# Kernel optimization log

Hardware: AMD Instinct MI355X
Metric: run time of the kernel (lower is better)

## Reference

```python
import jax, jax.numpy as jnp
from jax import lax

D_MODEL = 1024
BATCH = 4
SEQ = 8192
DEPTH = 1

N_META = 16
HEAD_DIM = 64
SB_HEADS = D_MODEL // (2 * HEAD_DIM)
RW_HEADS = D_MODEL // (2 * HEAD_DIM)
SB_WIDTH = SB_HEADS * HEAD_DIM
RW_WIDTH = RW_HEADS * HEAD_DIM
DECAY_LORA = 64
AAA_LORA = 64
GATE_LORA = 128
RW_SHIFT_WIDTH = 3 * RW_WIDTH + DECAY_LORA + AAA_LORA + GATE_LORA
P_IN = 3 * SB_WIDTH + RW_SHIFT_WIDTH + 2 * D_MODEL
D_FF = -(-8 * D_MODEL // (3 * 256)) * 256
Q_BLOCK = 128
RMS_EPS = 1e-6
GN_EPS = 64e-5


def rms_norm(x, g):
    xf = x.astype(jnp.float32)
    y = xf * lax.rsqrt(jnp.mean(xf * xf, axis=-1, keepdims=True) + RMS_EPS)
    return (y * g.astype(jnp.float32)).astype(x.dtype)


def token_shift(p, mu):
    prev = jnp.pad(p, ((0, 0), (1, 0), (0, 0)))[:, :-1]
    return p + mu * (prev - p)


def sb_block(q_blk, q_pos, k, v):
    T = k.shape[2]
    z = jnp.einsum('bhqd,bhsd->bhqs', q_blk, k).astype(jnp.float32) * (HEAD_DIM ** -0.5)
    visible = jnp.arange(T)[None, :] < q_pos[:, None]
    neg_log_1m_beta = jnp.where(visible, jax.nn.softplus(z), 0.0)
    between = lax.cumsum(neg_log_1m_beta, axis=3, reverse=True) - neg_log_1m_beta
    weights = jnp.where(visible, jnp.exp(jax.nn.log_sigmoid(z) - between), 0.0)
    return jnp.einsum('bhqs,bhsd->bhqd', weights.astype(v.dtype), v)


def stick_breaking_attention(q, k, v):
    B, T, _ = q.shape
    S = T - N_META
    nb = S // Q_BLOCK
    to_heads = lambda t: t.reshape(B, T, SB_HEADS, HEAD_DIM).transpose(0, 2, 1, 3)
    q, k, v = to_heads(q), to_heads(k), to_heads(v)
    lead = sb_block(q[:, :, :N_META], jnp.arange(N_META), k, v)
    qb = q[:, :, N_META:].reshape(B, SB_HEADS, nb, Q_BLOCK, HEAD_DIM).transpose(2, 0, 1, 3, 4)
    starts = N_META + Q_BLOCK * jnp.arange(nb)
    body = lambda args: sb_block(args[0], args[1] + jnp.arange(Q_BLOCK), k, v)
    out = lax.map(body, (qb, starts))
    out = out.transpose(1, 2, 0, 3, 4).reshape(B, SB_HEADS, S, HEAD_DIM)
    o = jnp.concatenate([lead, out], axis=2)
    return o.transpose(0, 2, 1, 3).reshape(B, T, SB_WIDTH)


def rwkv7_scan(r, decay, k, v, kk, a):
    B, T, H, N = r.shape

    def step(S, inp):
        r_t, w_t, k_t, v_t, kk_t, a_t = inp
        sa = jnp.einsum('bhvk,bhk->bhv', S, -kk_t)
        S = (S * w_t[:, :, None, :] + sa[..., None] * (kk_t * a_t)[:, :, None, :]
             + v_t[..., None] * k_t[:, :, None, :])
        y = jnp.einsum('bhvk,bhk->bhv', S, r_t)
        return S, y

    xs = tuple(jnp.moveaxis(t, 1, 0) for t in (r, decay, k, v, kk, a))
    S0 = jnp.zeros((B, H, N, N), jnp.float32)
    _, ys = lax.scan(step, S0, xs)
    return jnp.moveaxis(ys, 0, 1)


def rwkv7_time_mix(r, k, v, xw, xa, xg, decay_up, decay_base, aaa_up, aaa_base, gate_up,
                   k_k, k_a, r_k, ln_gain, ln_bias):
    B, T, _ = r.shape
    f32 = jnp.float32
    heads = lambda t: t.astype(f32).reshape(B, T, RW_HEADS, HEAD_DIM)
    w_log = -jax.nn.softplus(-(decay_base + jnp.tanh(xw) @ decay_up)) - 0.5
    decay = jnp.exp(-jnp.exp(w_log.astype(f32)))
    a = jax.nn.sigmoid(aaa_base + xa @ aaa_up)
    g = jax.nn.sigmoid(xg) @ gate_up
    kk = heads(k * k_k)
    kk = kk / jnp.maximum(jnp.sqrt(jnp.sum(kk * kk, axis=-1, keepdims=True)), 1e-12)
    k = k * (1.0 + (a - 1.0) * k_a)
    rh, kh, vh, ah = heads(r), heads(k), heads(v), heads(a)
    y = rwkv7_scan(rh, heads(decay), kh, vh, kk, ah)
    mu = jnp.mean(y, axis=-1, keepdims=True)
    var = jnp.mean(jnp.square(y - mu), axis=-1, keepdims=True)
    y = ((y - mu) * lax.rsqrt(var + GN_EPS)).reshape(B, T, RW_WIDTH)
    y = y * ln_gain.astype(f32) + ln_bias.astype(f32)
    bonus = jnp.sum(rh * kh * r_k.astype(f32), axis=-1, keepdims=True) * vh
    y = (y + bonus.reshape(B, T, RW_WIDTH)) * g.astype(f32)
    return y.astype(r.dtype)


def setup_inputs(seed: int = 0) -> dict:
    key = jax.random.key(seed)
    ks = jax.random.split(key, 26)
    nrm = lambda k, shape, s: jax.random.normal(k, shape, jnp.float32) * s
    L = DEPTH
    return {
        'x': nrm(ks[0], (BATCH, SEQ, D_MODEL), 1.0),
        'meta_tokens': nrm(ks[1], (N_META, D_MODEL), 1.0),
        'norm_mix_pre': 1.0 + nrm(ks[2], (L, D_MODEL), 0.05),
        'norm_mix_post': 1.0 + nrm(ks[3], (L, D_MODEL), 0.05),
        'w_in': nrm(ks[4], (L, D_MODEL, P_IN), D_MODEL ** -0.5),
        'rw_shift_mu': jax.random.uniform(ks[5], (L, RW_SHIFT_WIDTH), jnp.float32),
        'rw_decay_up': nrm(ks[6], (L, DECAY_LORA, RW_WIDTH), 0.5 * DECAY_LORA ** -0.5),
        'rw_decay_base': jax.random.uniform(ks[7], (L, RW_WIDTH), jnp.float32, -6.0, -1.0),
        'rw_aaa_up': nrm(ks[8], (L, AAA_LORA, RW_WIDTH), AAA_LORA ** -0.5),
        'rw_aaa_base': nrm(ks[9], (L, RW_WIDTH), 0.1),
        'rw_gate_up': nrm(ks[10], (L, GATE_LORA, RW_WIDTH), GATE_LORA ** -0.5),
        'rw_k_k': 0.85 + nrm(ks[11], (L, RW_WIDTH), 0.1),
        'rw_k_a': 1.0 + nrm(ks[12], (L, RW_WIDTH), 0.1),
        'rw_r_k': nrm(ks[13], (L, RW_HEADS, HEAD_DIM), 0.1),
        'rw_ln_gain': 1.0 + nrm(ks[14], (L, RW_WIDTH), 0.05),
        'rw_ln_bias': nrm(ks[15], (L, RW_WIDTH), 0.02),
        'w_branch_sb': nrm(ks[16], (L, SB_WIDTH, D_MODEL), SB_WIDTH ** -0.5),
        'w_branch_rw': nrm(ks[17], (L, RW_WIDTH, D_MODEL), RW_WIDTH ** -0.5),
        'w_out': nrm(ks[18], (L, D_MODEL, D_MODEL), D_MODEL ** -0.5),
        'norm_ffn_pre': 1.0 + nrm(ks[19], (L, D_MODEL), 0.05),
        'norm_ffn_post': 1.0 + nrm(ks[20], (L, D_MODEL), 0.05),
        'w_ffn_gate': nrm(ks[21], (L, D_MODEL, D_FF), D_MODEL ** -0.5),
        'w_ffn_up': nrm(ks[22], (L, D_MODEL, D_FF), D_MODEL ** -0.5),
        'w_ffn_down': nrm(ks[23], (L, D_FF, D_MODEL), D_FF ** -0.5),
    }


def reference(x, meta_tokens, norm_mix_pre, norm_mix_post, w_in, rw_shift_mu, rw_decay_up,
              rw_decay_base, rw_aaa_up, rw_aaa_base, rw_gate_up, rw_k_k, rw_k_a, rw_r_k,
              rw_ln_gain, rw_ln_bias, w_branch_sb, w_branch_rw, w_out, norm_ffn_pre,
              norm_ffn_post, w_ffn_gate, w_ffn_up, w_ffn_down):
    B = x.shape[0]
    meta = jnp.broadcast_to(meta_tokens[None].astype(x.dtype), (B, N_META, D_MODEL))
    h = jnp.concatenate([meta, x], axis=1)
    cut = [3 * SB_WIDTH, 3 * SB_WIDTH + RW_SHIFT_WIDTH, 3 * SB_WIDTH + RW_SHIFT_WIDTH + D_MODEL]
    rw_cut = [RW_WIDTH, 2 * RW_WIDTH, 3 * RW_WIDTH, 3 * RW_WIDTH + DECAY_LORA,
              3 * RW_WIDTH + DECAY_LORA + AAA_LORA]
    for l in range(DEPTH):
        u = rms_norm(h, norm_mix_pre[l]) @ w_in[l]
        u_sb, u_rw, gate_sb, gate_rw = jnp.split(u, cut, axis=-1)
        sq, sk, sv = jnp.split(u_sb, 3, axis=-1)
        o_sb = stick_breaking_attention(sq, sk, sv)
        u_rw = token_shift(u_rw, rw_shift_mu[l])
        rr, rk, rv, rxw, rxa, rxg = jnp.split(u_rw, rw_cut, axis=-1)
        o_rw = rwkv7_time_mix(rr, rk, rv, rxw, rxa, rxg, rw_decay_up[l], rw_decay_base[l],
                              rw_aaa_up[l], rw_aaa_base[l], rw_gate_up[l], rw_k_k[l], rw_k_a[l],
                              rw_r_k[l], rw_ln_gain[l], rw_ln_bias[l])
        merged = (jax.nn.sigmoid(gate_sb) * (o_sb @ w_branch_sb[l])
                  + jax.nn.sigmoid(gate_rw) * (o_rw @ w_branch_rw[l]))
        h = h + rms_norm(merged @ w_out[l], norm_mix_post[l])
        f = rms_norm(h, norm_ffn_pre[l])
        f = (jax.nn.silu(f @ w_ffn_gate[l]) * (f @ w_ffn_up[l])) @ w_ffn_down[l]
        h = h + rms_norm(f, norm_ffn_post[l])
    return h[:, N_META:]
```

## Files before the change

kernel.hip:

```cpp
#include <hip/hip_runtime.h>
#include <hip/hip_cooperative_groups.h>
#include <cstdio>
#include <cstdint>
#include <type_traits>
namespace cg = cooperative_groups;

#ifndef MULTI_LAUNCH
#define MULTI_LAUNCH 0
#endif

typedef unsigned short bf16_t;
typedef short bf16x8 __attribute__((ext_vector_type(8)));
typedef float f32x4 __attribute__((ext_vector_type(4)));
typedef float f32x2 __attribute__((ext_vector_type(2)));
typedef unsigned u32x2 __attribute__((ext_vector_type(2)));
typedef unsigned u32x4 __attribute__((ext_vector_type(4)));
typedef _Float16 h16x2 __attribute__((ext_vector_type(2)));
typedef _Float16 h16x4 __attribute__((ext_vector_type(4)));
typedef _Float16 h16x8 __attribute__((ext_vector_type(8)));

constexpr int D = 1024, NB = 4, SEQ = 8192, NMETA = 16, T = SEQ + NMETA, TP = 8320, MP = NB * TP, MS = NB * SEQ;
constexpr int PIN = 5376, DFF = 2816, NH = 8, RWS = 1792;
constexpr float RMS_EPS = 1e-6f, GN_EPS = 64e-5f;

// ... 59 lines not shown
#define XB_XCNT(j)  (256  + 64 * (j))
#define XB_XSUB(j)  (1280 + 64 * (j))
#define XB_XGEN(j)  (2304 + 64 * (j))
#define XB_TOP      3328
#define XB_TOPGEN   3392
#define XCD_BAR_WORDS 3456
#define XB_SPIN_CAP (1u << 18)
__device__ __forceinline__ unsigned xb_ld(unsigned* p)              { return __hip_atomic_load(p, __ATOMIC_RELAXED, __HIP_MEMORY_SCOPE_AGENT); }
__device__ __forceinline__ unsigned xb_add(unsigned* p, unsigned v) { return __hip_atomic_fetch_add(p, v, __ATOMIC_RELAXED, __HIP_MEMORY_SCOPE_AGENT); }
__device__ __forceinline__ unsigned xb_xcc_id() { return (unsigned)__builtin_amdgcn_s_getreg((3 << 11) | 20) & 0xFu; }
#define XB_SPIN(cond, bar) do { unsigned _sp = 0; while (cond) { __builtin_amdgcn_s_sleep(1); \
    if ((++_sp & 255u) == 0u) { if (xb_ld(&(bar)[XB_TMO])) break; if (_sp > XB_SPIN_CAP) { atomicAdd(&(bar)[XB_TMO], 1u); break; } } } } while (0)
struct XcdBarrier { unsigned* bar; unsigned x; volatile LAS unsigned* st; };
__device__ __forceinline__ XcdBarrier xcd_barrier_post(unsigned* bar, volatile LAS unsigned* st) {
    XcdBarrier b; b.bar = bar; b.x = xb_xcc_id(); b.st = st;
    if (threadIdx.x == 0) (void)xb_add(&bar[XB_XCNT(b.x)], 1u);
    return b;
}
__device__ __forceinline__ void xcd_barrier_complete(unsigned* bar, unsigned x, unsigned& nloc, unsigned& nx) {
    const unsigned G = gridDim.x * gridDim.y * gridDim.z;
    unsigned sum, cnt, mine, sp = 0u;
    for (;;) {
        sum = 0u; cnt = 0u; mine = 0u;
#pragma unroll
        for (unsigned j = 0; j < 16; ++j) { const unsigned c = xb_ld(&bar[XB_XCNT(j)]); sum += c; cnt += (c > 0u) ? 1u : 0u; mine = (j == x) ? c : mine; }
        if (sum == G) break;
        __builtin_amdgcn_s_sleep(1);
        if ((++sp & 255u) == 0u) { if (xb_ld(&bar[XB_TMO])) break; if (sp > XB_SPIN_CAP) { atomicAdd(&bar[XB_TMO], 1u); break; } }
    }
    nloc = mine > 0u ? mine : 1u; nx = cnt > 0u ? cnt : 1u;
}
__device__ __forceinline__ void xcd_barrier(const XcdBarrier& b) {
    asm volatile("s_waitcnt vmcnt(0)" ::: "memory");
    __syncthreads();
    if (threadIdx.x == 0) {
        unsigned* bar = b.bar;
        __builtin_amdgcn_s_waitcnt(0);
        unsigned nloc = b.st[0], nx = b.st[1];
        if (nloc == 0u) { xcd_barrier_complete(bar, b.x, nloc, nx); b.st[0] = nloc; b.st[1] = nx; }
        const unsigned old = xb_add(&bar[XB_XSUB(b.x)], 1u);
        const unsigned gen = old / nloc;
        if (old + 1u == (gen + 1u) * nloc) {
            __builtin_amdgcn_fence(__ATOMIC_RELEASE, "agent");
            asm volatile("s_waitcnt vmcnt(0)" ::: "memory");
            const unsigned og = xb_add(&bar[XB_TOP], 1u);
            const unsigned tg = og / nx;
            if (og + 1u == (tg + 1u) * nx) xb_add(&bar[XB_TOPGEN], 1u);
            else XB_SPIN(xb_ld(&bar[XB_TOPGEN]) == tg, bar);
            __builtin_amdgcn_fence(__ATOMIC_ACQUIRE, "agent");
            xb_add(&bar[XB_XGEN(b.x)], 1u);
            asm volatile("s_waitcnt vmcnt(0)" ::: "memory");
        } else {
            XB_SPIN(xb_ld(&bar[XB_XGEN(b.x)]) == gen, bar);
            __builtin_amdgcn_fence(__ATOMIC_ACQUIRE, "agent");
            asm volatile("s_waitcnt vmcnt(0)" ::: "memory");
        }
    }
    __syncthreads();
}

constexpr int BM = 256, BK = 64, HALF = 128, HTB = HALF * BK * 2, NXCD = 8, WGM = 8;
__device__ __forceinline__ int lds_byte(int r, int c) { const int st = (r >> 4) * 2 + (c >> 5), rr = r & 15, cc = c & 31, ob = rr * 64 + cc * 2; return st * 1024 + (ob ^ (((ob >> 9) & 1) << 5)); }
__device__ __forceinline__ void stage_rc(int b, int& R, int& C) { const int st = b / 1024, sb = b % 1024, swz = sb ^ (((sb >> 9) & 1) << 5); R = (st >> 1) * 16 + swz / 64; C = (st & 1) * 32 + (swz % 64) / 2; }
struct Unit { int pm, pn; };
struct Sched {
    int nM, nN, nwg, G, c;
    __device__ __forceinline__ bool next(int i, Unit& u) const {
        const long L = (long)i * G + c; if (L >= nwg) return false;
        int wgid = (int)L; { const int q = nwg / NXCD, r = nwg % NXCD, xcd = wgid % NXCD, off = wgid / NXCD; wgid = (xcd < r ? xcd * (q + 1) : r * (q + 1) + (xcd - r) * q) + off; }
        const int nig = WGM * nN, gid = wgid / nig, fm = gid * WGM, gsz = (nM - fm) < WGM ? (nM - fm) : WGM;
        u.pm = fm + ((wgid % nig) % gsz); u.pn = (wgid % nig) / gsz; return true;
    }
};

template <class Epi>
__device__ __forceinline__ void gemm_phase(const bf16_t* __restrict__ Ag, const bf16_t* __restrict__ Btg, const int K, const int nM, const int nN, const Epi& E,
                                           const int G = (int)gridDim.x, const int c = (int)blockIdx.x, const int pn_from = 1 << 30, const int pn_add = 0) {
    LAS unsigned char* lds = (LAS unsigned char*)smem;
    const int tid = threadIdx.x, wid = __builtin_amdgcn_readfirstlane(tid >> 6), lane = tid & 63, wr = wid >> 2, wc = wid & 3, fr = lane & 15, fq = lane >> 4;
    const int nt = K / BK;
    Sched S; S.nM = nM; S.nN = nN; S.nwg = nM * nN; S.G = G; S.c = c;
    unsigned voffA[2], voffB[2];
#pragma unroll
    for (int i = 0; i < 2; ++i) { int R, C; stage_rc(tid * 16 + i * 8192, R, C); voffA[i] = (unsigned)(R * K + C) * 2u; voffB[i] = voffA[i]; }
    const size_t kstep = (size_t)(BK * 2);
    const size_t hstep = (size_t)HALF * K * 2;
    const size_t tstep = 2 * hstep;
    const unsigned ldsw = (unsigned)wid * 1024u;
    const int aoff = lds_byte(wr * 64 + fr, fq * 8), boff = lds_byte(wc * 32 + fr, fq * 8);
#define PG8_SA(b, h) (((b) * 2 + (h)) * HTB)
#define PG8_SB(b, h) ((4 + (b) * 2 + (h)) * HTB)
#define PG8_STAGE(bufoff, gbase, voff) do { _Pragma("unroll") for (int _i = 0; _i < 2; ++_i) \
        __builtin_amdgcn_global_load_lds((const unsigned*)((const char*)(gbase) + (voff)[_i]), (LAS unsigned*)(lds + (bufoff) + ldsw + _i * 8192), 16, 0, 0); } while (0)
#define PG8_LDA(dst, b, h) do { _Pragma("unroll") for (int m = 0; m < 4; ++m) _Pragma("unroll") for (int k = 0; k < 2; ++k) dst[m][k] = *(const LAS bf16x8*)(lds + PG8_SA(b, h) + aoff + m * 2048 + k * 1024); } while (0)
#define PG8_LDB(dst, b, h) do { _Pragma("unroll") for (int n = 0; n < 2; ++n) _Pragma("unroll") for (int k = 0; k < 2; ++k) dst[n][k] = *(const LAS bf16x8*)(lds + PG8_SB(b, h) + boff + n * 2048 + k * 1024); } while (0)
#define PG8_MMA(ai, bj, At, Bt) do { __builtin_amdgcn_s_setprio(1); _Pragma("unroll") for (int m = 0; m < 4; ++m) _Pragma("unroll") for (int n = 0; n < 2; ++n) _Pragma("unroll") for (int k = 0; k < 2; ++k) \
        acc[ai][bj][m][n] = __builtin_amdgcn_mfma_f32_16x16x32_bf16(Bt[n][k], At[m][k], acc[ai][bj][m][n], 0, 0, 0); __builtin_amdgcn_s_setprio(0); } while (0)
#define PG8_WAIT_V(n) asm volatile("s_waitcnt vmcnt(" #n ")" ::: "memory")
#define PG8_WAIT_L(n) asm volatile("s_waitcnt lgkmcnt(" #n ")" ::: "memory")
#define PG8_BAR __builtin_amdgcn_s_barrier()
#define PG8_SCHED __builtin_amdgcn_sched_barrier(0)
    Unit cur, nxt; int ui = 0;
    __syncthreads();
    if (!S.next(0, cur)) return;
    if (cur.pn >= pn_from) cur.pn += pn_add;
    f32x4 acc[2][2][4][2];
#pragma unroll
    for (int a = 0; a < 2; ++a)
#pragma unroll
        for (int b = 0; b < 2; ++b)
#pragma unroll
            for (int m = 0; m < 4; ++m)
#pragma unroll
                for (int n = 0; n < 2; ++n) acc[a][b][m][n] = (f32x4){0.f, 0.f, 0.f, 0.f};
    bf16x8 At[4][2], B0[2][2], B1[2][2];
    const char* cA = (const char*)Ag + (size_t)cur.pm * tstep; const char* cB = (const char*)Btg + (size_t)cur.pn * tstep;
    PG8_STAGE(PG8_SB(0, 0), cB, voffB); PG8_STAGE(PG8_SA(0, 0), cA, voffA); PG8_STAGE(PG8_SB(0, 1), cB + hstep, voffB); PG8_STAGE(PG8_SA(0, 1), cA + hstep, voffA);
    if (wr == 1) PG8_BAR;
    PG8_WAIT_V(4); PG8_BAR;
    PG8_STAGE(PG8_SB(1, 0), cB + kstep, voffB); PG8_STAGE(PG8_SA(1, 0), cA + kstep, voffA); PG8_STAGE(PG8_SB(1, 1), cB + hstep + kstep, voffB);
    PG8_WAIT_V(6); PG8_BAR;
    for (;;) {
        const bool has_next = S.next(ui + 1, nxt);
        if (has_next && nxt.pn >= pn_from) nxt.pn += pn_add;
        const char* nA = has_next ? (const char*)Ag + (size_t)nxt.pm * tstep : cA; const char* nB = has_next ? (const char*)Btg + (size_t)nxt.pn * tstep : cB;
        for (int t = 0; t < nt; t += 2) {
            const bool last = (t == nt - 2);
            const char* a1 = cA + (size_t)(t + 1) * kstep;
            const char* a2 = last ? nA : cA + (size_t)(t + 2) * kstep; const char* b2 = last ? nB : cB + (size_t)(t + 2) * kstep;
            const char* a3 = a2 + kstep; const char* b3 = b2 + kstep;
            PG8_LDB(B0, 0, 0); PG8_SCHED; PG8_LDA(At, 0, 0); PG8_STAGE(PG8_SA(1, 1), a1 + hstep, voffA);
            PG8_WAIT_L(8); PG8_BAR; PG8_WAIT_L(0); PG8_MMA(0, 0, At, B0); PG8_BAR; PG8_SCHED;
            PG8_LDB(B1, 0, 1); PG8_STAGE(PG8_SB(0, 0), b2, voffB);
            PG8_BAR; PG8_WAIT_L(0); PG8_MMA(0, 1, At, B1); PG8_BAR;
            PG8_LDA(At, 0, 1); PG8_STAGE(PG8_SA(0, 0), a2, voffA);
            PG8_BAR; PG8_WAIT_L(0); PG8_MMA(1, 0, At, B0); PG8_BAR; PG8_SCHED;
            PG8_STAGE(PG8_SB(0, 1), b2 + hstep, voffB);
            PG8_WAIT_V(6); PG8_BAR; PG8_MMA(1, 1, At, B1); PG8_BAR;
            PG8_LDB(B0, 1, 0); PG8_SCHED; PG8_LDA(At, 1, 0); PG8_STAGE(PG8_SA(0, 1), a2 + hstep, voffA);
            PG8_WAIT_L(8); PG8_BAR; PG8_WAIT_L(0); PG8_MMA(0, 0, At, B0); PG8_BAR; PG8_SCHED;
            PG8_LDB(B1, 1, 1); PG8_STAGE(PG8_SB(1, 0), b3, voffB);
            PG8_BAR; PG8_WAIT_L(0); PG8_MMA(0, 1, At, B1); PG8_BAR;
            PG8_LDA(At, 1, 1); PG8_STAGE(PG8_SA(1, 0), a3, voffA);
            PG8_BAR; PG8_WAIT_L(0); PG8_MMA(1, 0, At, B0); PG8_BAR; PG8_SCHED;
            PG8_STAGE(PG8_SB(1, 1), b3 + hstep, voffB);
            PG8_WAIT_V(6); PG8_BAR; PG8_MMA(1, 1, At, B1); PG8_BAR;
        }
        {
            const int brow = cur.pm * BM, bcol = cur.pn * BM;
#pragma unroll
            for (int ai = 0; ai < 2; ++ai)
#pragma unroll
                for (int m = 0; m < 4; ++m) {
#pragma unroll
                    for (int bj = 0; bj < 2; ++bj)
                        E(brow + ai * HALF + wr * 64 + m * 16 + fr, bcol + bj * HALF + wc * 32, fq, acc[ai][bj][m][0], acc[ai][bj][m][1]);
                    asm volatile("" ::: "memory");
                }
        }
        if (!has_next) break;
#pragma unroll
        for (int a = 0; a < 2; ++a)
#pragma unroll
            for (int b = 0; b < 2; ++b)
#pragma unroll
                for (int m = 0; m < 4; ++m)
#pragma unroll
                    for (int n = 0; n < 2; ++n) acc[a][b][m][n] = (f32x4){0.f, 0.f, 0.f, 0.f};
        cur = nxt; cA = nA; cB = nB; ++ui;
    }
    PG8_WAIT_V(0);
    if (wr == 0) PG8_BAR;
    PG8_BAR;
#undef PG8_SA
#undef PG8_SB
#undef PG8_STAGE
#undef PG8_LDA
#undef PG8_LDB
#undef PG8_MMA
#undef PG8_WAIT_V
#undef PG8_WAIT_L
#undef PG8_BAR
#undef PG8_SCHED
}

struct EpiInProj {
    bf16_t* qkv; _Float16* urw; bf16_t* gates;
    __device__ __forceinline__ void one(int row, int col, const f32x4& v) const {
        if (col < 1536) {
            const int which = col >> 9, hc = col & 511, h = hc >> 6, d = hc & 63, b = row / TP, t = row - b * TP;
            const float s = which == 0 ? 0.125f : 1.0f;
            u32x2 w; w.x = pk_bf16(v[0] * s, v[1] * s); w.y = pk_bf16(v[2] * s, v[3] * s);
            *(u32x2*)(qkv + (size_t)which * (QKV_ONE / 2) + ((size_t)(b * NH + h) * TP + t) * 64 + d) = w;
        } else if (col < 3328) {
            h16x4 o; o[0] = (_Float16)v[0]; o[1] = (_Float16)v[1]; o[2] = (_Float16)v[2]; o[3] = (_Float16)v[3];
            *(h16x4*)(urw + (size_t)row * RWS + (col - 1536)) = o;
        } else {
            const int b = row / TP, t = row - b * TP;
            if (t >= NMETA && t < T) {
                u32x2 w; w.x = pk_bf16(sigmoidf_(v[0]), sigmoidf_(v[1])); w.y = pk_bf16(sigmoidf_(v[2]), sigmoidf_(v[3]));
                *(u32x2*)(gates + (size_t)(b * SEQ + t - NMETA) * 2048 + (col - 3328)) = w;
            }
        }
    }
    __device__ __forceinline__ void operator()(int row, int col32, int fq, const f32x4& v0, const f32x4& v1) const {
        if (col32 >= 1536 && col32 < 3072) {
            const int c = col32 - 1536, pos = (c & ~63) + fq * 16 + ((c & 63) >> 4) * 4;
            h16x8 o;
#pragma unroll
            for (int j = 0; j < 4; ++j) { o[j] = (_Float16)v0[j]; o[4 + j] = (_Float16)v1[j]; }
            *(h16x8*)(urw + (size_t)row * RWS + pos) = o;
        } else { one(row, col32 + 4 * fq, v0); one(row, col32 + 16 + 4 * fq, v1); }
    }
};
struct EpiBranch1 {
    bf16_t* t1; const bf16_t* gates;
    __device__ __forceinline__ void one(int row, int col, const f32x4& v) const {
        const u32x2 g = *(const u32x2*)(gates + (size_t)row * 2048 + col);
        f32x4 o; o[0] = v[0] * __uint_as_float(g.x << 16); o[1] = v[1] * __uint_as_float(g.x & 0xffff0000u); o[2] = v[2] * __uint_as_float(g.y << 16); o[3] = v[3] * __uint_as_float(g.y & 0xffff0000u);
        u32x2 w; w.x = pk_bf16(o[0], o[1]); w.y = pk_bf16(o[2], o[3]);
        *(u32x2*)(t1 + (size_t)row * D + col) = w;
    }
    __device__ __forceinline__ void operator()(int row, int col32, int fq, const f32x4& v0, const f32x4& v1) const { one(row, col32 + 4 * fq, v0); one(row, col32 + 16 + 4 * fq, v1); }
};
struct EpiBranch2 {
    const bf16_t* t1; const bf16_t* gates; bf16_t* m;
    __device__ __forceinline__ void one(int row, int col, const f32x4& v) const {
        const u32x2 g = *(const u32x2*)(gates + (size_t)row * 2048 + 1024 + col);
        const u32x2 ta = *(const u32x2*)(t1 + (size_t)row * D + col);
        const f32x4 a = {__uint_as_float(ta.x << 16), __uint_as_float(ta.x & 0xffff0000u), __uint_as_float(ta.y << 16), __uint_as_float(ta.y & 0xffff0000u)};
        f32x4 o; o[0] = a[0] + v[0] * __uint_as_float(g.x << 16); o[1] = a[1] + v[1] * __uint_as_float(g.x & 0xffff0000u); o[2] = a[2] + v[2] * __uint_as_float(g.y << 16); o[3] = a[3] + v[3] * __uint_as_float(g.y & 0xffff0000u);
        u32x2 w; w.x = pk_bf16(o[0], o[1]); w.y = pk_bf16(o[2], o[3]);
        *(u32x2*)(m + (size_t)row * D + col) = w;
    }
    __device__ __forceinline__ void operator()(int row, int col32, int fq, const f32x4& v0, const f32x4& v1) const { one(row, col32 + 4 * fq, v0); one(row, col32 + 16 + 4 * fq, v1); }
};
struct EpiF32 {
    float* o;
    __device__ __forceinline__ void operator()(int row, int col32, int fq, const f32x4& v0, const f32x4& v1) const {
        *(f32x4*)(o + (size_t)row * D + col32 + 4 * fq) = v0; *(f32x4*)(o + (size_t)row * D + col32 + 16 + 4 * fq) = v1;
    }
};
struct EpiGU {
    bf16_t* act;
    __device__ __forceinline__ void operator()(int row, int col32, int fq, const f32x4& v0, const f32x4& v1) const {
        float o[4];
#pragma unroll
        for (int j = 0; j < 4; ++j) o[j] = v0[j] * sigmoidf_(v0[j]) * v1[j];
        u32x2 w; w.x = pk_bf16(o[0], o[1]); w.y = pk_bf16(o[2], o[3]);
        *(u32x2*)(act + (size_t)row * DFF + (col32 >> 5) * 16 + 4 * fq) = w;
    }
};

__device__ __forceinline__ void transpose_tile(const float* __restrict__ src, int K, int N, bf16_t* __restrict__ dst, int ldd, int koff, int mode, int tile) {
    float* scr = (float*)smem;
    const int ntn = N / 128, kb = tile / ntn, nb = tile % ntn, k0 = kb * 64, n0 = nb * 128, tid = threadIdx.x;
    f32x4 v[4];
#pragma unroll
    for (int i = 0; i < 4; ++i) { const int idx = tid + 512 * i, kk = idx >> 5, n4 = idx & 31; v[i] = *(const f32x4*)(src + (size_t)(k0 + kk) * N + n0 + n4 * 4); }
#pragma unroll
    for (int i = 0; i < 4; ++i) { const int idx = tid + 512 * i, kk = idx >> 5, n4 = idx & 31;
#pragma unroll
        for (int c = 0; c < 4; ++c) scr[kk * 129 + n4 * 4 + c] = v[i][c]; }
    __syncthreads();
#pragma unroll
    for (int i = 0; i < 2; ++i) {
        const int o = tid + 512 * i, n = o >> 3, kc = (o & 7) * 8;
        u32x4 w;
        w.x = pk_bf16(scr[(kc + 0) * 129 + n], scr[(kc + 1) * 129 + n]); w.y = pk_bf16(scr[(kc + 2) * 129 + n], scr[(kc + 3) * 129 + n]);
        w.z = pk_bf16(scr[(kc + 4) * 129 + n], scr[(kc + 5) * 129 + n]); w.w = pk_bf16(scr[(kc + 6) * 129 + n], scr[(kc + 7) * 129 + n]);
        const int f = n0 + n;
        const int drow = mode == 0 ? f : ((f >> 4) * 32 + (mode == 2 ? 16 : 0) + (f & 15));
        *(u32x4*)(dst + (size_t)drow * ldd + koff + k0 + kc) = w;
    }
    __syncthreads();
}

__device__ __forceinline__ void phase0(const Params& p) {
    unsigned char* ws = p.ws;
    if (blockIdx.x == 0 && threadIdx.x < 64) ((unsigned*)(ws + WS_CTL))[threadIdx.x] = 0u;
    constexpr int J0 = 16 * 42, J1 = 8 * 8, J3 = 16 * 8, J4 = 16 * 22, J6 = 44 * 8, J7 = 4, J9 = 8;
    constexpr int NT = J0 + 2 * J1 + J3 + 2 * J4 + J6 + 2 * J7 + J9;
    constexpr int NR = MP / 32;
    for (int it = blockIdx.x; it < NT + NR; it += gridDim.x) {
        if (it >= NR) {
            int r = it - NR;
            if (r < J0) { transpose_tile(p.in[4], D, PIN, (bf16_t*)(ws + WS_WIN), D, 0, 0, r); continue; } r -= J0;
            if (r < J1) { transpose_tile(p.in[16], 512, D, (bf16_t*)(ws + WS_WSB), 512, 0, 0, r); continue; } r -= J1;
            if (r < J1) { transpose_tile(p.in[17], 512, D, (bf16_t*)(ws + WS_WRW), 512, 0, 0, r); continue; } r -= J1;
            if (r < J3) { transpose_tile(p.in[18], D, D, (bf16_t*)(ws + WS_WOUT), D, 0, 0, r); continue; } r -= J3;
            if (r < J4) { transpose_tile(p.in[21], D, DFF, (bf16_t*)(ws + WS_WGU), D, 0, 1, r); continue; } r -= J4;
            if (r < J4) { transpose_tile(p.in[22], D, DFF, (bf16_t*)(ws + WS_WGU), D, 0, 2, r); continue; } r -= J4;
            if (r < J6) { transpose_tile(p.in[23], DFF, D, (bf16_t*)(ws + WS_WD), DFF, 0, 0, r); continue; } r -= J6;
            if (r < J7) { transpose_tile(p.in[6], 64, 512, (bf16_t*)(ws + WS_WL), 256, 0, 0, r); continue; } r -= J7;
            if (r < J7) { transpose_tile(p.in[8], 64, 512, (bf16_t*)(ws + WS_WL), 256, 64, 0, r); continue; } r -= J7;
            transpose_tile(p.in[10], 128, 512, (bf16_t*)(ws + WS_WL), 256, 128, 0, r);
        } else {
            const int lane = threadIdx.x & 63, row0 = it * 32 + (threadIdx.x >> 6) * 4;
            f32x4 v[4][4];
#pragma unroll
            for (int r = 0; r < 4; ++r) {
                const int row = row0 + r, b = row / TP, t = row - b * TP;
                const float* src = t < NMETA ? p.in[1] + (size_t)t * D : p.in[0] + ((size_t)b * SEQ + (t < T ? t - NMETA : 0)) * D;
#pragma unroll
                for (int j = 0; j < 4; ++j) v[r][j] = *(const f32x4*)(src + 4 * lane + 256 * j);
            }
            f32x4 g[4];
#pragma unroll
            for (int j = 0; j < 4; ++j) g[j] = *(const f32x4*)(p.in[2] + 4 * lane + 256 * j);
#pragma unroll
            for (int r = 0; r < 4; ++r) {
                const int row = row0 + r, b = row / TP, t = row - b * TP;
                float ss = 0.f;
#pragma unroll
                for (int j = 0; j < 4; ++j) ss += (v[r][j][0] * v[r][j][0] + v[r][j][1] * v[r][j][1]) + (v[r][j][2] * v[r][j][2] + v[r][j][3] * v[r][j][3]);
                const float rs = t < T ? rsqrtf(wave_sum(ss) * (1.0f / D) + RMS_EPS) : 0.f;
                bf16_t* orow = (bf16_t*)(ws + O_A0) + (size_t)row * D;
#pragma unroll
                for (int j = 0; j < 4; ++j) {
                    u32x2 w; w.x = pk_bf16(v[r][j][0] * rs * g[j][0], v[r][j][1] * rs * g[j][1]); w.y = pk_bf16(v[r][j][2] * rs * g[j][2], v[r][j][3] * rs * g[j][3]);
                    *(u32x2*)(orow + 4 * lane + 256 * j) = w;
                }
            }
        }
    }
}

__device__ __forceinline__ void phase1(const Params& p) {
    unsigned char* ws = p.ws;
    EpiInProj epi{(bf16_t*)(ws + R_QKV), (_Float16*)(ws + R_URW), (bf16_t*)p.out};
    gemm_phase((const bf16_t*)(ws + O_A0), (const bf16_t*)(ws + WS_WIN), D, MP / BM, 7, epi, (int)gridDim.x, (int)blockIdx.x, 0, 6);
}

constexpr int SI_R = 0, SI_W = 1, SI_K = 2, SI_V = 3, SI_KK = 4, SI_B = 5;
constexpr int ALD = 264;
constexpr int P2_WLS = 64 * ALD * 2;
constexpr int P2_MU = P2_WLS;
constexpr int P2_AL = P2_MU + 1024;
__device__ __forceinline__ void phase2_main(const Params& p) {
    unsigned char* ws = p.ws;
    const int tid = threadIdx.x, wave = tid >> 6, lane = tid & 63, fr = lane & 15, fq = lane >> 4;
    const int h = blockIdx.x & 7, nslot = (gridDim.x >> 3) * 8, slot = (blockIdx.x >> 3) * 8 + wave;
    const _Float16* urw = (const _Float16*)(ws + R_URW);
    const float* mu = p.in[5];
    bf16_t* WLs = (bf16_t*)smem;
    float* mus = (float*)(smem + P2_MU);
    bf16_t* Al = (bf16_t*)(smem + P2_AL) + wave * (16 * ALD);
    __syncthreads();
    {
        const bf16_t* WL = (const bf16_t*)(ws + WS_WL) + (size_t)h * 64 * 256;
#pragma unroll
        for (int i = 0; i < 4; ++i) { const int idx = tid + 512 * i, row = idx >> 5, c16 = idx & 31; *(u32x4*)(WLs + row * ALD + c16 * 8) = *(const u32x4*)(WL + row * 256 + c16 * 8); }
        if (tid < 256) mus[tid] = mu[1536 + tid];
    }
    __syncthreads();
    if (blockIdx.x >= nslot) return;
    _Float16* SI = (_Float16*)(ws + R_SI);
    bf16_t* G = (bf16_t*)(ws + R_G);
    constexpr size_t SIE = (size_t)MP * 512;
#pragma unroll 1
    for (int g = slot; g < NB * 514; g += nslot) {
        const int ub = g / 514, ui = g - ub * 514, row0 = ub * TP + ui * 16;
        {
            const int half = lane >> 5, pc = (lane & 31) * 8;
            const float sA = pc < 64 ? 2.f : 1.f, sC = pc < 64 ? -1.f : 0.f;
            const bool lin = pc >= 64 && pc < 128;
            const f32x4 mA = *(const f32x4*)(mu + 1536 + pc), mB = *(const f32x4*)(mu + 1536 + pc + 4);
            h16x8 c[8], pv[8];
#pragma unroll
            for (int q = 0; q < 8; ++q) {
                const int rowa = row0 + 2 * q + half, ta = rowa % TP;
                const _Float16* cur = urw + (size_t)rowa * RWS + 1536 + pc;
                c[q] = *(const h16x8*)cur;
                pv[q] = *(const h16x8*)(ta > 0 ? cur - RWS : cur);
            }
#pragma unroll
            for (int q = 0; q < 8; ++q) {
                const int ta = (row0 + 2 * q + half) % TP;
                float o[8];
#pragma unroll
                for (int e = 0; e < 8; ++e) {
                    const float cf = (float)c[q][e], pf = ta > 0 ? (float)pv[q][e] : 0.f;
                    const float xs = cf + (e < 4 ? mA[e & 3] : mB[e & 3]) * (pf - cf);
                    const float sg = __builtin_amdgcn_rcpf(1.0f + __expf(-sA * xs));
                    o[e] = lin ? xs : sA * sg + sC;
                }
                u32x4 w; w.x = pk_bf16(o[0], o[1]); w.y = pk_bf16(o[2], o[3]); w.z = pk_bf16(o[4], o[5]); w.w = pk_bf16(o[6], o[7]);
                *(u32x4*)(Al + (2 * q + half) * ALD + pc) = w;
            }
        }
        asm volatile("s_waitcnt lgkmcnt(0)" ::: "memory");
        __builtin_amdgcn_wave_barrier();
        f32x4 acc[4];
        auto lora = [&](auto kbeg_c, auto ksteps_c) {
            constexpr int kbeg = decltype(kbeg_c)::value, ksteps = decltype(ksteps_c)::value;
#pragma unroll
            for (int n = 0; n < 4; ++n) acc[n] = (f32x4){0.f, 0.f, 0.f, 0.f};
#pragma unroll
            for (int ks = 0; ks < ksteps; ++ks) {
                const bf16x8 af = *(const bf16x8*)(Al + fr * ALD + kbeg + ks * 32 + fq * 8);
#pragma unroll
                for (int n = 0; n < 4; ++n) {
                    const bf16x8 wf = *(const bf16x8*)(WLs + (n * 16 + fr) * ALD + kbeg + ks * 32 + fq * 8);
                    acc[n] = __builtin_amdgcn_mfma_f32_16x16x32_bf16(wf, af, acc[n], 0, 0, 0);
                }
            }
        };
        const int row = row0 + fr, b = row / TP, t = row - b * TP;
        const size_t base = ((size_t)(b * NH + h) * TP + t) * 64;
        const _Float16* ur = urw + (size_t)row * RWS;
        const size_t pb = base + fq * 16;
        lora(std::integral_constant<int, 0>{}, std::integral_constant<int, 2>{});
        {
// ... 295 lines not shown
        asm volatile("s_waitcnt lgkmcnt(0)" ::: "memory");
        __builtin_amdgcn_s_barrier();
        if (kb < 0) continue;
        const bf16_t* Ks = slots + (kb & 1) * SLOT; const bf16_t* Vt = Ks + 64 * KLD;
        f32x4 z[4];
#pragma unroll
        for (int n = 0; n < 4; ++n) {
            z[n] = (f32x4){0.f, 0.f, 0.f, 0.f};
#pragma unroll
            for (int s = 0; s < 2; ++s) {
                const bf16x8 kf = *(const bf16x8*)(Ks + (n * 16 + fr) * KLD + s * 32 + fq * 8);
                z[n] = __builtin_amdgcn_mfma_f32_16x16x32_bf16(kf, qf[s], z[n], 0, 0, 0);
            }
        }
        float sp[4][4], lt[4], ex[4], sg[4];
#pragma unroll
        for (int n = 0; n < 4; ++n) {
#pragma unroll
            for (int j = 0; j < 4; ++j) { const int s = kb * 64 + n * 16 + fq * 4 + j; sp[n][j] = s < tq ? softplusf_(z[n][j]) : 0.f; }
            sp[n][2] += sp[n][3]; sp[n][1] += sp[n][2]; sp[n][0] += sp[n][1];
            lt[n] = sp[n][0];
            const float a = __shfl_xor(lt[n], 16), pr = lt[n] + a, c = __shfl_xor(pr, 32);
            ex[n] = fq == 3 ? 0.f : (fq == 2 ? a : (fq == 1 ? c : a + c));
            sg[n] = pr + c;
        }
        float nsuf[4]; nsuf[3] = 0.f; nsuf[2] = sg[3]; nsuf[1] = nsuf[2] + sg[2]; nsuf[0] = nsuf[1] + sg[1];
        float wgt[4][4];
#pragma unroll
        for (int n = 0; n < 4; ++n)
#pragma unroll
            for (int j = 0; j < 4; ++j) {
                const int s = kb * 64 + n * 16 + fq * 4 + j;
                const float C = Arow + nsuf[n] + ex[n] + sp[n][j];
                wgt[n][j] = s < tq ? __expf(z[n][j] - C) : 0.f;
            }
        Arow += nsuf[0] + sg[0];
#pragma unroll
        for (int ks = 0; ks < 2; ++ks) {
            u32x4 pw; pw.x = pk_bf16(wgt[2 * ks][0], wgt[2 * ks][1]); pw.y = pk_bf16(wgt[2 * ks][2], wgt[2 * ks][3]);
            pw.z = pk_bf16(wgt[2 * ks + 1][0], wgt[2 * ks + 1][1]); pw.w = pk_bf16(wgt[2 * ks + 1][2], wgt[2 * ks + 1][3]);
            const bf16x8 pf = __builtin_bit_cast(bf16x8, pw);
#pragma unroll
            for (int nd = 0; nd < 4; ++nd) {
                u32x4 vw;
                const u32x2 v0 = *(const u32x2*)(Vt + (nd * 16 + fr) * KLD + (2 * ks) * 16 + fq * 4);
                const u32x2 v1 = *(const u32x2*)(Vt + (nd * 16 + fr) * KLD + (2 * ks + 1) * 16 + fq * 4);
                vw.x = v0.x; vw.y = v0.y; vw.z = v1.x; vw.w = v1.y;
                O[nd] = __builtin_amdgcn_mfma_f32_16x16x32_bf16(pf, __builtin_bit_cast(bf16x8, vw), O[nd], 0, 0, 0);
            }
        }
    }
    __syncthreads();
    bf16_t* osb = (bf16_t*)(ws + O_OSB);
#pragma unroll
    for (int j = 0; j < 4; ++j) {
        const int t = t0 + wave * 16 + fq * 4 + j;
        if (t >= NMETA && t < T) {
#pragma unroll
            for (int nd = 0; nd < 4; ++nd) osb[(size_t)(b * SEQ + t - NMETA) * 512 + h * 64 + nd * 16 + fr] = (bf16_t)(pk_bf16(O[nd][j], 0.f) & 0xffffu);
        }
    }
}

constexpr int N_SCAN = 128, N_ATTN = 32 * 65;
__device__ __forceinline__ void sub_barrier(unsigned* ctr, unsigned target, bool arrive) {
    asm volatile("s_waitcnt vmcnt(0)" ::: "memory");
    __syncthreads();
    if (threadIdx.x == 0) {
        if (arrive) { __builtin_amdgcn_fence(__ATOMIC_RELEASE, "agent"); asm volatile("s_waitcnt vmcnt(0)" ::: "memory"); (void)xb_add(ctr, 1u); }
        unsigned sp = 0u;
        while (xb_ld(ctr) < target) { __builtin_amdgcn_s_sleep(2); if (++sp > (1u << 22)) break; }
        __builtin_amdgcn_fence(__ATOMIC_ACQUIRE, "agent");
        asm volatile("s_waitcnt vmcnt(0)" ::: "memory");
    }
    __syncthreads();
}
__device__ __forceinline__ void phase3(const Params& p) {
    unsigned char* ws = p.ws;
    unsigned* ctl = (unsigned*)(ws + WS_CTL);
    const int nother = (int)gridDim.x - N_SCAN;
    if ((int)blockIdx.x < N_SCAN) {
        scan_unit(p, blockIdx.x);
    } else {
        EpiInProj epi{(bf16_t*)(ws + R_QKV), (_Float16*)(ws + R_URW), (bf16_t*)p.out};
        gemm_phase((const bf16_t*)(ws + O_A0), (const bf16_t*)(ws + WS_WIN), D, MP / BM, 14, epi, nother, (int)blockIdx.x - N_SCAN, 6, 7);
        sub_barrier(ctl + 256, (unsigned)nother, true);
        for (int it = (int)blockIdx.x - N_SCAN; it < 128; it += nother) phase2_kmax(p, it);
        sub_barrier(ctl + 320, (unsigned)nother, true);
    }
    sub_barrier(ctl + 320, (unsigned)nother, false);
    volatile int* slot = (volatile int*)(smem + 131072 - 16);
    for (;;) {
        __syncthreads();
        if (threadIdx.x == 0) *slot = (int)atomicAdd(ctl, 1u);
        __syncthreads();
        const int u = *slot;
        if (u >= N_ATTN) break;
        attn_unit(p, u);
    }
}

__device__ __forceinline__ void phase3c(const Params& p) {
    unsigned char* ws = p.ws;
    const _Float16* SI = (const _Float16*)(ws + R_SI);
    constexpr size_t SIE = (size_t)MP * 512;
    const bf16_t* Y = (const bf16_t*)(ws + O_Y);
    const bf16_t* G = (const bf16_t*)(ws + R_G);
    bf16_t* orw = (bf16_t*)(ws + O_ORW);
    const int tid = threadIdx.x, sub = tid & 15;
    constexpr int U = 4;
    for (int it = blockIdx.x; it < 32 * 64; it += gridDim.x) {
        const int bh = it >> 6, c4 = it & 63, b = bh >> 3, h = bh & 7;
        const int c = h * 64 + sub * 4;
        const f32x4 gain = *(const f32x4*)(p.in[14] + c), bias = *(const f32x4*)(p.in[15] + c), rk = *(const f32x4*)(p.in[13] + c);
        u32x2 yb2[U]; f32x4 y[U]; h16x4 r4[U], k4[U], v4[U]; u32x2 g2[U];
#pragma unroll
        for (int u = 0; u < U; ++u) {
            const int t = NMETA + (c4 * U + u) * 32 + (tid >> 4);
            const size_t base = ((size_t)bh * TP + t) * 64 + sub * 4;
            const size_t pbase = ((size_t)bh * TP + t) * 64 + (sub & 3) * 16 + (sub >> 2) * 4;
            yb2[u] = *(const u32x2*)(Y + base);
            r4[u] = *(const h16x4*)(SI + SI_R * SIE + pbase); k4[u] = *(const h16x4*)(SI + SI_K * SIE + pbase); v4[u] = *(const h16x4*)(SI + SI_V * SIE + base);
            g2[u] = *(const u32x2*)(G + pbase);
        }
#pragma unroll
        for (int u = 0; u < U; ++u) {
            const int t = NMETA + (c4 * U + u) * 32 + (tid >> 4);
            y[u][0] = __uint_as_float(yb2[u].x << 16); y[u][1] = __uint_as_float(yb2[u].x & 0xffff0000u); y[u][2] = __uint_as_float(yb2[u].y << 16); y[u][3] = __uint_as_float(yb2[u].y & 0xffff0000u);
            const float mean = reduce16((y[u][0] + y[u][1]) + (y[u][2] + y[u][3])) * (1.0f / 64.0f);
            const f32x4 dy = y[u] - mean;
            const float var = reduce16((dy[0] * dy[0] + dy[1] * dy[1]) + (dy[2] * dy[2] + dy[3] * dy[3])) * (1.0f / 64.0f);
            const float rs = rsqrtf(var + GN_EPS);
            float bs = 0.f;
#pragma unroll
            for (int j = 0; j < 4; ++j) bs += (float)r4[u][j] * (float)k4[u][j] * rk[j];
            bs = reduce16(bs);
            const float gg[4] = {__uint_as_float(g2[u].x << 16), __uint_as_float(g2[u].x & 0xffff0000u), __uint_as_float(g2[u].y << 16), __uint_as_float(g2[u].y & 0xffff0000u)};
            float o[4];
#pragma unroll
            for (int j = 0; j < 4; ++j) o[j] = (dy[j] * rs * gain[j] + bias[j] + bs * (float)v4[u][j]) * gg[j];
            u32x2 w; w.x = pk_bf16(o[0], o[1]); w.y = pk_bf16(o[2], o[3]);
            *(u32x2*)(orw + (size_t)(b * SEQ + t - NMETA) * 512 + c) = w;
        }
    }
}

__device__ __forceinline__ void phase4(const Params& p) {
    unsigned char* ws = p.ws;
    EpiBranch1 e1{(bf16_t*)(ws + O_T1), (const bf16_t*)p.out};
    EpiBranch2 e2{(const bf16_t*)(ws + O_T1), (const bf16_t*)p.out, (bf16_t*)(ws + O_M)};
    gemm_phase((const bf16_t*)(ws + O_OSB), (const bf16_t*)(ws + WS_WSB), 512, MS / BM, D / BM, e1);
    gemm_phase((const bf16_t*)(ws + O_ORW), (const bf16_t*)(ws + WS_WRW), 512, MS / BM, D / BM, e2);
}
__device__ __forceinline__ void phase5(const Params& p) {
    unsigned char* ws = p.ws;
    EpiF32 e{(float*)(ws + O_P)};
    gemm_phase((const bf16_t*)(ws + O_M), (const bf16_t*)(ws + WS_WOUT), D, MS / BM, D / BM, e);
}
__device__ __forceinline__ void phase6(const Params& p) {
    unsigned char* ws = p.ws;
    const int lane = threadIdx.x & 63;
    f32x4 g1[4], g2[4];
#pragma unroll
    for (int j = 0; j < 4; ++j) { g1[j] = *(const f32x4*)(p.in[3] + 4 * lane + 256 * j); g2[j] = *(const f32x4*)(p.in[19] + 4 * lane + 256 * j); }
    for (int it = blockIdx.x; it < MS / 16; it += gridDim.x) {
        const int row0 = it * 16 + (threadIdx.x >> 6) * 2;
        f32x4 v[2][4], x[2][4];
// ... 135 lines not shown
```

Measured before the change: 2.031 ms.

## Permute B-tile row loading so GEMM epilogues write contiguous 16-byte chunks

```diff
diff --git a/kernel.hip b/kernel.hip
--- a/kernel.hip
+++ b/kernel.hip
@@ -165,7 +165,9 @@
     Sched S; S.nM = nM; S.nN = nN; S.nwg = nM * nN; S.G = G; S.c = c;
     unsigned voffA[2], voffB[2];
 #pragma unroll
-    for (int i = 0; i < 2; ++i) { int R, C; stage_rc(tid * 16 + i * 8192, R, C); voffA[i] = (unsigned)(R * K + C) * 2u; voffB[i] = voffA[i]; }
+    for (int i = 0; i < 2; ++i) { int R, C; stage_rc(tid * 16 + i * 8192, R, C);
+        const int Rb = Epi::PERM ? ((R & ~31) + 8 * ((R & 15) >> 2) + 4 * ((R & 31) >> 4) + (R & 3)) : R;
+        voffA[i] = (unsigned)(R * K + C) * 2u; voffB[i] = (unsigned)(Rb * K + C) * 2u; }
     const size_t kstep = (size_t)(BK * 2);
     const size_t hstep = (size_t)HALF * K * 2;
     const size_t tstep = 2 * hstep;
@@ -235,9 +237,7 @@
             for (int ai = 0; ai < 2; ++ai)
 #pragma unroll
                 for (int m = 0; m < 4; ++m) {
-#pragma unroll
-                    for (int bj = 0; bj < 2; ++bj)
-                        E(brow + ai * HALF + wr * 64 + m * 16 + fr, bcol + bj * HALF + wc * 32, fq, acc[ai][bj][m][0], acc[ai][bj][m][1]);
+                    E.row(brow + ai * HALF + wr * 64 + m * 16 + fr, bcol + wc * 32, fq, acc[ai][0][m][0], acc[ai][0][m][1], acc[ai][1][m][0], acc[ai][1][m][1]);
                     asm volatile("" ::: "memory");
                 }
         }
@@ -267,7 +267,8 @@
 #undef PG8_SCHED
 }
 
-struct EpiInProj {
+template <bool PERM_> struct EpiInProj {
+    static constexpr bool PERM = PERM_;
     bf16_t* qkv; _Float16* urw; bf16_t* gates;
     __device__ __forceinline__ void one(int row, int col, const f32x4& v) const {
         if (col < 1536) {
@@ -286,52 +287,76 @@
             }
         }
     }
-    __device__ __forceinline__ void operator()(int row, int col32, int fq, const f32x4& v0, const f32x4& v1) const {
-        if (col32 >= 1536 && col32 < 3072) {
-            const int c = col32 - 1536, pos = (c & ~63) + fq * 16 + ((c & 63) >> 4) * 4;
-            h16x8 o;
-#pragma unroll
-            for (int j = 0; j < 4; ++j) { o[j] = (_Float16)v0[j]; o[4 + j] = (_Float16)v1[j]; }
-            *(h16x8*)(urw + (size_t)row * RWS + pos) = o;
-        } else { one(row, col32 + 4 * fq, v0); one(row, col32 + 16 + 4 * fq, v1); }
-    }
+    __device__ __forceinline__ void half(int row, int col32, int fq, const f32x4& v0, const f32x4& v1) const {
+        if constexpr (PERM_) {
+            const int col = col32 + 8 * fq, b = row / TP, t = row - b * TP;
+            if (col < 1536) {
+                const int which = col >> 9, hc = col & 511, h = hc >> 6, d = hc & 63;
+                const float s = which == 0 ? 0.125f : 1.0f;
+                u32x4 w; w.x = pk_bf16(v0[0] * s, v0[1] * s); w.y = pk_bf16(v0[2] * s, v0[3] * s); w.z = pk_bf16(v1[0] * s, v1[1] * s); w.w = pk_bf16(v1[2] * s, v1[3] * s);
+                *(u32x4*)(qkv + (size_t)which * (QKV_ONE / 2) + ((size_t)(b * NH + h) * TP + t) * 64 + d) = w;
+            } else if (t >= NMETA && t < T) {
+                u32x4 w; w.x = pk_bf16(sigmoidf_(v0[0]), sigmoidf_(v0[1])); w.y = pk_bf16(sigmoidf_(v0[2]), sigmoidf_(v0[3]));
+                w.z = pk_bf16(sigmoidf_(v1[0]), sigmoidf_(v1[1])); w.w = pk_bf16(sigmoidf_(v1[2]), sigmoidf_(v1[3]));
+                *(u32x4*)(gates + (size_t)(b * SEQ + t - NMETA) * 2048 + (col - 3328)) = w;
+            }
+        } else {
+            if (col32 >= 1536 && col32 < 3072) {
+                const int c = col32 - 1536, pos = (c & ~63) + fq * 16 + ((c & 63) >> 4) * 4;
+                h16x8 o;
+#pragma unroll
+                for (int j = 0; j < 4; ++j) { o[j] = (_Float16)v0[j]; o[4 + j] = (_Float16)v1[j]; }
+                *(h16x8*)(urw + (size_t)row * RWS + pos) = o;
+            } else { one(row, col32 + 4 * fq, v0); one(row, col32 + 16 + 4 * fq, v1); }
+        }
+    }
+    __device__ __forceinline__ void row(int r, int col32, int fq, const f32x4& a00, const f32x4& a01, const f32x4& a10, const f32x4& a11) const { half(r, col32, fq, a00, a01); half(r, col32 + HALF, fq, a10, a11); }
 };
+__device__ __forceinline__ void bf8_to_f(const u32x4& g, float (&f)[8]) {
+#pragma unroll
+    for (int i = 0; i < 4; ++i) { f[2 * i] = __uint_as_float(g[i] << 16); f[2 * i + 1] = __uint_as_float(g[i] & 0xffff0000u); }
+}
 struct EpiBranch1 {
+    static constexpr bool PERM = true;
     bf16_t* t1; const bf16_t* gates;
-    __device__ __forceinline__ void one(int row, int col, const f32x4& v) const {
-        const u32x2 g = *(const u32x2*)(gates + (size_t)row * 2048 + col);
-        f32x4 o; o[0] = v[0] * __uint_as_float(g.x << 16); o[1] = v[1] * __uint_as_float(g.x & 0xffff0000u); o[2] = v[2] * __uint_as_float(g.y << 16); o[3] = v[3] * __uint_as_float(g.y & 0xffff0000u);
-        u32x2 w; w.x = pk_bf16(o[0], o[1]); w.y = pk_bf16(o[2], o[3]);
-        *(u32x2*)(t1 + (size_t)row * D + col) = w;
-    }
-    __device__ __forceinline__ void operator()(int row, int col32, int fq, const f32x4& v0, const f32x4& v1) const { one(row, col32 + 4 * fq, v0); one(row, col32 + 16 + 4 * fq, v1); }
+    __device__ __forceinline__ void half(int row, int col32, int fq, const f32x4& v0, const f32x4& v1) const {
+        const int col = col32 + 8 * fq;
+        float g[8]; bf8_to_f(*(const u32x4*)(gates + (size_t)row * 2048 + col), g);
+        u32x4 w; w.x = pk_bf16(v0[0] * g[0], v0[1] * g[1]); w.y = pk_bf16(v0[2] * g[2], v0[3] * g[3]); w.z = pk_bf16(v1[0] * g[4], v1[1] * g[5]); w.w = pk_bf16(v1[2] * g[6], v1[3] * g[7]);
+        *(u32x4*)(t1 + (size_t)row * D + col) = w;
+    }
+    __device__ __forceinline__ void row(int r, int col32, int fq, const f32x4& a00, const f32x4& a01, const f32x4& a10, const f32x4& a11) const { half(r, col32, fq, a00, a01); half(r, col32 + HALF, fq, a10, a11); }
 };
 struct EpiBranch2 {
+    static constexpr bool PERM = true;
     const bf16_t* t1; const bf16_t* gates; bf16_t* m;
-    __device__ __forceinline__ void one(int row, int col, const f32x4& v) const {
-        const u32x2 g = *(const u32x2*)(gates + (size_t)row * 2048 + 1024 + col);
-        const u32x2 ta = *(const u32x2*)(t1 + (size_t)row * D + col);
-        const f32x4 a = {__uint_as_float(ta.x << 16), __uint_as_float(ta.x & 0xffff0000u), __uint_as_float(ta.y << 16), __uint_as_float(ta.y & 0xffff0000u)};
-        f32x4 o; o[0] = a[0] + v[0] * __uint_as_float(g.x << 16); o[1] = a[1] + v[1] * __uint_as_float(g.x & 0xffff0000u); o[2] = a[2] + v[2] * __uint_as_float(g.y << 16); o[3] = a[3] + v[3] * __uint_as_float(g.y & 0xffff0000u);
-        u32x2 w; w.x = pk_bf16(o[0], o[1]); w.y = pk_bf16(o[2], o[3]);
-        *(u32x2*)(m + (size_t)row * D + col) = w;
-    }
-    __device__ __forceinline__ void operator()(int row, int col32, int fq, const f32x4& v0, const f32x4& v1) const { one(row, col32 + 4 * fq, v0); one(row, col32 + 16 + 4 * fq, v1); }
+    __device__ __forceinline__ void half(int row, int col32, int fq, const f32x4& v0, const f32x4& v1) const {
+        const int col = col32 + 8 * fq;
+        float g[8], a[8]; bf8_to_f(*(const u32x4*)(gates + (size_t)row * 2048 + 1024 + col), g); bf8_to_f(*(const u32x4*)(t1 + (size_t)row * D + col), a);
+        u32x4 w; w.x = pk_bf16(a[0] + v0[0] * g[0], a[1] + v0[1] * g[1]); w.y = pk_bf16(a[2] + v0[2] * g[2], a[3] + v0[3] * g[3]);
+        w.z = pk_bf16(a[4] + v1[0] * g[4], a[5] + v1[1] * g[5]); w.w = pk_bf16(a[6] + v1[2] * g[6], a[7] + v1[3] * g[7]);
+        *(u32x4*)(m + (size_t)row * D + col) = w;
+    }
+    __device__ __forceinline__ void row(int r, int col32, int fq, const f32x4& a00, const f32x4& a01, const f32x4& a10, const f32x4& a11) const { half(r, col32, fq, a00, a01); half(r, col32 + HALF, fq, a10, a11); }
 };
 struct EpiF32 {
+    static constexpr bool PERM = true;
     float* o;
-    __device__ __forceinline__ void operator()(int row, int col32, int fq, const f32x4& v0, const f32x4& v1) const {
-        *(f32x4*)(o + (size_t)row * D + col32 + 4 * fq) = v0; *(f32x4*)(o + (size_t)row * D + col32 + 16 + 4 * fq) = v1;
+    __device__ __forceinline__ void row(int r, int col32, int fq, const f32x4& a00, const f32x4& a01, const f32x4& a10, const f32x4& a11) const {
+        float* q = o + (size_t)r * D + col32 + 8 * fq;
+        *(f32x4*)q = a00; *(f32x4*)(q + 4) = a01; *(f32x4*)(q + HALF) = a10; *(f32x4*)(q + HALF + 4) = a11;
     }
 };
 struct EpiGU {
+    static constexpr bool PERM = true;
     bf16_t* act;
-    __device__ __forceinline__ void operator()(int row, int col32, int fq, const f32x4& v0, const f32x4& v1) const {
-        float o[4];
-#pragma unroll
-        for (int j = 0; j < 4; ++j) o[j] = v0[j] * sigmoidf_(v0[j]) * v1[j];
-        u32x2 w; w.x = pk_bf16(o[0], o[1]); w.y = pk_bf16(o[2], o[3]);
-        *(u32x2*)(act + (size_t)row * DFF + (col32 >> 5) * 16 + 4 * fq) = w;
+    __device__ __forceinline__ void row(int r, int col32, int fq, const f32x4& g0, const f32x4& g1, const f32x4& u0, const f32x4& u1) const {
+        float o[8];
+#pragma unroll
+        for (int j = 0; j < 4; ++j) { o[j] = g0[j] * sigmoidf_(g0[j]) * u0[j]; o[4 + j] = g1[j] * sigmoidf_(g1[j]) * u1[j]; }
+        u32x4 w; w.x = pk_bf16(o[0], o[1]); w.y = pk_bf16(o[2], o[3]); w.z = pk_bf16(o[4], o[5]); w.w = pk_bf16(o[6], o[7]);
+        const int pn = col32 >> 8, cin = (col32 & 255) + 8 * fq;
+        *(u32x4*)(act + (size_t)r * DFF + pn * 128 + cin) = w;
     }
 };
 
@@ -353,7 +378,7 @@
         w.x = pk_bf16(scr[(kc + 0) * 129 + n], scr[(kc + 1) * 129 + n]); w.y = pk_bf16(scr[(kc + 2) * 129 + n], scr[(kc + 3) * 129 + n]);
         w.z = pk_bf16(scr[(kc + 4) * 129 + n], scr[(kc + 5) * 129 + n]); w.w = pk_bf16(scr[(kc + 6) * 129 + n], scr[(kc + 7) * 129 + n]);
         const int f = n0 + n;
-        const int drow = mode == 0 ? f : ((f >> 4) * 32 + (mode == 2 ? 16 : 0) + (f & 15));
+        const int drow = mode == 0 ? f : ((f >> 7) * 256 + (mode == 2 ? 128 : 0) + (f & 127));
         *(u32x4*)(dst + (size_t)drow * ldd + koff + k0 + kc) = w;
     }
     __syncthreads();
@@ -411,7 +436,7 @@
 
 __device__ __forceinline__ void phase1(const Params& p) {
     unsigned char* ws = p.ws;
-    EpiInProj epi{(bf16_t*)(ws + R_QKV), (_Float16*)(ws + R_URW), (bf16_t*)p.out};
+    EpiInProj<false> epi{(bf16_t*)(ws + R_QKV), (_Float16*)(ws + R_URW), (bf16_t*)p.out};
     gemm_phase((const bf16_t*)(ws + O_A0), (const bf16_t*)(ws + WS_WIN), D, MP / BM, 7, epi, (int)gridDim.x, (int)blockIdx.x, 0, 6);
 }
 
@@ -873,7 +898,7 @@
     if ((int)blockIdx.x < N_SCAN) {
         scan_unit(p, blockIdx.x);
     } else {
-        EpiInProj epi{(bf16_t*)(ws + R_QKV), (_Float16*)(ws + R_URW), (bf16_t*)p.out};
+        EpiInProj<true> epi{(bf16_t*)(ws + R_QKV), (_Float16*)(ws + R_URW), (bf16_t*)p.out};
         gemm_phase((const bf16_t*)(ws + O_A0), (const bf16_t*)(ws + WS_WIN), D, MP / BM, 14, epi, nother, (int)blockIdx.x - N_SCAN, 6, 7);
         sub_barrier(ctl + 256, (unsigned)nother, true);
         for (int it = (int)blockIdx.x - N_SCAN; it < 128; it += nother) phase2_kmax(p, it);
```

New measurement: 1.960 ms. 1.04x faster.
